# Performance work log

Measured on AMD Instinct MI355X. Metric: run time of the kernel, lower is better.

Reference implementation:

```python
import math
import jax, jax.numpy as jnp
from jax import lax

D_MODEL = 1024
BATCH = 4
SEQ = 8192
DEPTH = 2

GRID_W = 64
CTX_LEN = 256
N_BRANCH = 4
BRANCH_WIDTH = 256
POOL_WIDTH = 256
POOL_GROUPS = 4
POOL_GROUP_DIM = POOL_WIDTH // POOL_GROUPS
POOL_WINDOWS = (2, 4, 8, 16)
NA_HEADS = 4
NA_HEAD_DIM = 64
NA_WIDTH = NA_HEADS * NA_HEAD_DIM
NA_ROWS = 8
NA_COLS = 16
DIFF_HEADS = 4
DIFF_HEAD_DIM = 32
DIFF_QK_WIDTH = DIFF_HEADS * 2 * DIFF_HEAD_DIM
DIFF_V_WIDTH = DIFF_HEADS * 2 * DIFF_HEAD_DIM
MLA_HEADS = 4
MLA_NOPE_DIM = 64
MLA_ROPE_DIM = 32
MLA_V_DIM = 64
MLA_Q_RANK = 256
MLA_KV_RANK = 128
FFN_HIDDEN = 2816
N_ADA = 9
ROPE_BASE = 10000.0
Q_BLOCK = 128
NORM_EPS = 1e-6
NEG_INF = -1e30
MIX_SPLITS = (POOL_WIDTH, NA_WIDTH, NA_WIDTH, NA_WIDTH, DIFF_QK_WIDTH, DIFF_QK_WIDTH, DIFF_V_WIDTH, MLA_Q_RANK, MLA_KV_RANK, MLA_ROPE_DIM, N_BRANCH * D_MODEL)
MIX_IN_WIDTH = sum(MIX_SPLITS)


def rmsnorm(x, g):
    xf = x.astype(jnp.float32)
    y = xf * lax.rsqrt(jnp.mean(xf * xf, axis=-1, keepdims=True) + NORM_EPS)
    return (y * g.astype(jnp.float32)).astype(x.dtype)


def modulate(xn, shift, scale):
    return xn * (1 + scale) + shift


def swiglu(x, w_in, w_out):
    a, b = jnp.split(x @ w_in, 2, axis=-1)
    return (jax.nn.silu(a) * b) @ w_out


def split_heads(t, h):
    b, n, _ = t.shape
    return t.reshape(b, n, h, -1).transpose(0, 2, 1, 3)


def merge_heads(t):
    b, h, n, d = t.shape
    return t.transpose(0, 2, 1, 3).reshape(b, n, h * d)


def split_mix(proj):
    points, acc = [], 0
    for w in MIX_SPLITS[:-1]:
        acc += w
        points.append(acc)
    return jnp.split(proj, points, axis=-1)


def rope_tables(n, rot_dim):
    t = jnp.arange(n, dtype=jnp.int32)
    pos = jnp.stack([t // GRID_W, t % GRID_W], axis=0).astype(jnp.float32)
    half = rot_dim // 2
    inv = ROPE_BASE ** (-jnp.arange(0, half, 2, dtype=jnp.float32) / half)
    ang = pos[:, :, None] * inv
    return jnp.cos(ang), jnp.sin(ang)


def apply_axial_rope(x, cos, sin):
    half = x.shape[-1] // 2
    quarter = half // 2
    outs = []
    for a in range(2):
        xa = x[..., a * half:(a + 1) * half].astype(jnp.float32)
        x1, x2 = xa[..., :quarter], xa[..., quarter:]
        outs.append(x1 * cos[a] - x2 * sin[a])
        outs.append(x1 * sin[a] + x2 * cos[a])
    return jnp.concatenate(outs, axis=-1).astype(x.dtype)


def sweep_query_blocks(fn, q, axis):
    n = q.shape[axis]
    nb = n // Q_BLOCK
    qb = q.reshape(q.shape[:axis] + (nb, Q_BLOCK) + q.shape[axis + 1:])
    qb = jnp.moveaxis(qb, axis, 0)
    out = lax.map(fn, qb)
    out = jnp.moveaxis(out, 0, 2)
    return out.reshape(out.shape[:2] + (n, out.shape[-1]))


def softmax_attend(q, k, v, scale):
    s = jnp.einsum('bhqd,bhkd->bhqk', q, k).astype(jnp.float32) * scale
    p = jax.nn.softmax(s, axis=-1).astype(v.dtype)
    return jnp.einsum('bhqk,bhkd->bhqd', p, v)


def centred_mean_minus_self(u, w):
    n = u.shape[1]
    cs = jnp.cumsum(u.astype(jnp.float32), axis=1)
    cs = jnp.pad(cs, ((0, 0), (1, 0), (0, 0)))
    i = jnp.arange(n)
    lo = jnp.clip(i - w // 2, 0, n)
    hi = jnp.clip(i - w // 2 + w, 0, n)
    cnt = (hi - lo).astype(jnp.float32)
    mean = (cs[:, hi] - cs[:, lo]) / cnt[None, :, None]
    return mean.astype(u.dtype) - u


def pool_mixer(u, w_grp, scale):
    b, n, _ = u.shape
    ug = u.reshape(b, n, POOL_GROUPS, POOL_GROUP_DIM)
    pooled = jnp.stack([centred_mean_minus_self(ug[:, :, g], w) for g, w in enumerate(POOL_WINDOWS)], axis=2)
    y = jnp.einsum('bngc,gce->bnge', pooled, w_grp).reshape(b, n, POOL_WIDTH)
    return y * scale


def neighbourhood_attention(q, k, v, kc, vc, rpb):
    b, h, n, dh = q.shape
    rows = n // GRID_W
    kr = min(NA_ROWS, rows)
    scale = dh ** -0.5
    r = jnp.arange(rows)
    key_rows = jnp.clip(r - kr // 2, 0, rows - kr)[:, None] + jnp.arange(kr)[None, :]
    j = jnp.arange(GRID_W)
    col_start = jnp.clip(j - NA_COLS // 2, 0, GRID_W - NA_COLS)
    col_ok = (j[None, :] >= col_start[:, None]) & (j[None, :] < col_start[:, None] + NA_COLS)
    dr = key_rows - r[:, None]
    dc = jnp.clip(j[None, :] - j[:, None] + NA_COLS - 1, 0, 2 * NA_COLS - 2)
    bias = jnp.take(rpb[:, dr + NA_ROWS - 1], dc, axis=-1).astype(jnp.float32)
    bias = jnp.where(col_ok, bias, NEG_INF).transpose(0, 1, 3, 2, 4)
    qg = q.reshape(b, h, rows, GRID_W, dh)
    kg = k.reshape(b, h, rows, GRID_W, dh)[:, :, key_rows]
    vg = v.reshape(b, h, rows, GRID_W, dh)[:, :, key_rows]
    s_loc = jnp.einsum('bhrqd,bhrikd->bhrqik', qg, kg).astype(jnp.float32) * scale + bias[None]
    s_ctx = jnp.einsum('bhrqd,bhld->bhrql', qg, kc).astype(jnp.float32) * scale
    n_loc = kr * GRID_W
    s = jnp.concatenate([s_loc.reshape(b, h, rows, GRID_W, n_loc), s_ctx], axis=-1)
    p = jax.nn.softmax(s, axis=-1).astype(v.dtype)
    p_loc = p[..., :n_loc].reshape(b, h, rows, GRID_W, kr, GRID_W)
    out = jnp.einsum('bhrqik,bhrikd->bhrqd', p_loc, vg) + jnp.einsum('bhrql,bhld->bhrqd', p[..., n_loc:], vc)
    return out.reshape(b, h, n, dh)


def diff_heads(t):
    b, n, _ = t.shape
    return t.reshape(b, n, DIFF_HEADS, 2, DIFF_HEAD_DIM).transpose(0, 2, 3, 1, 4)


def diff_attend(q, k, v, lam):
    s = jnp.einsum('bhcqd,bhckd->bhcqk', q, k).astype(jnp.float32) * DIFF_HEAD_DIM ** -0.5
    p = jax.nn.softmax(s, axis=-1)
    w = (p[:, :, 0] - lam * p[:, :, 1]).astype(v.dtype)
    return jnp.einsum('bhqk,bhke->bhqe', w, v)


def mla_project(qa, kva, kr, lp, rope):
    q = split_heads(rmsnorm(qa, lp['mla_q_norm_g']) @ lp['mla_w_qb'], MLA_HEADS)
    kv = split_heads(rmsnorm(kva, lp['mla_kv_norm_g']) @ lp['mla_w_kvb'], MLA_HEADS)
    q_nope, q_rope = q[..., :MLA_NOPE_DIM], q[..., MLA_NOPE_DIM:]
    k_nope, v = kv[..., :MLA_NOPE_DIM], kv[..., MLA_NOPE_DIM:]
    kr = kr[:, None]
    if rope is not None:
        q_rope = apply_axial_rope(q_rope, *rope)
        kr = apply_axial_rope(kr, *rope)
    q = jnp.concatenate([q_nope, q_rope], axis=-1)
    k = jnp.concatenate([k_nope, jnp.broadcast_to(kr, k_nope.shape[:-1] + (MLA_ROPE_DIM,))], axis=-1)
    return q, k, v


def merge_branches(ys, gate, w_branch, w_out):
    b, n, _ = gate.shape
    g = jax.nn.sigmoid(gate).reshape(b, n, N_BRANCH, D_MODEL)
    merged = g[:, :, 0] * (ys[0] @ w_branch[0])
    for i in range(1, N_BRANCH):
        merged = merged + g[:, :, i] * (ys[i] @ w_branch[i])
    return merged @ w_out


def token_mixing(u, uc, lp, lam_init, rope_diff, rope_mla, ctx_out):
    (a_pool, a_nq, a_nk, a_nv, a_dq, a_dk, a_dv, a_mq, a_mkv, a_mkr, a_gate) = split_mix(u @ lp['mix_w_in'])
    (c_pool, c_nq, c_nk, c_nv, c_dq, c_dk, c_dv, c_mq, c_mkv, c_mkr, c_gate) = split_mix(uc @ lp['mix_w_in'])
    y_pool = pool_mixer(a_pool, lp['pool_w'], lp['pool_scale'])
    nk_c, nv_c = split_heads(c_nk, NA_HEADS), split_heads(c_nv, NA_HEADS)
    y_na = merge_heads(neighbourhood_attention(split_heads(a_nq, NA_HEADS), split_heads(a_nk, NA_HEADS), split_heads(a_nv, NA_HEADS), nk_c, nv_c, lp['na_rpb']))
    dl = lp['diff_lambda'].astype(jnp.float32)
    lam = jnp.exp(jnp.sum(dl[0] * dl[1])) - jnp.exp(jnp.sum(dl[2] * dl[3])) + lam_init
    dq = apply_axial_rope(diff_heads(a_dq), *rope_diff)
    dk = apply_axial_rope(diff_heads(a_dk), *rope_diff)
    dv = split_heads(a_dv, DIFF_HEADS)
    dq_c, dk_c, dv_c = diff_heads(c_dq), diff_heads(c_dk), split_heads(c_dv, DIFF_HEADS)
    dk_all = jnp.concatenate([dk, dk_c], axis=3)
    dv_all = jnp.concatenate([dv, dv_c], axis=2)
    d_out = sweep_query_blocks(lambda qb: diff_attend(qb, dk_all, dv_all, lam), dq, axis=3)
    def diff_post(o):
        return merge_heads(rmsnorm(o, lp['diff_subln_g']) * (1.0 - lam_init))
    y_diff = diff_post(d_out)
    mla_scale = (MLA_NOPE_DIM + MLA_ROPE_DIM) ** -0.5
    mq, mk, mv = mla_project(a_mq, a_mkv, a_mkr, lp, rope_mla)
    mq_c, mk_c, mv_c = mla_project(c_mq, c_mkv, c_mkr, lp, None)
    mk_all = jnp.concatenate([mk, mk_c], axis=2)
    mv_all = jnp.concatenate([mv, mv_c], axis=2)
    y_mla = merge_heads(sweep_query_blocks(lambda qb: softmax_attend(qb, mk_all, mv_all, mla_scale), mq, axis=2))
    y = merge_branches([y_pool, y_na, y_diff, y_mla], a_gate, lp['branch_w_out'], lp['mix_w_out'])
    if not ctx_out:
        return y, None
    yc_pool = pool_mixer(c_pool, lp['pool_w'], lp['pool_scale'])
    yc_na = merge_heads(softmax_attend(split_heads(c_nq, NA_HEADS), nk_c, nv_c, NA_HEAD_DIM ** -0.5))
    yc_diff = diff_post(diff_attend(dq_c, dk_c, dv_c, lam))
    yc_mla = merge_heads(softmax_attend(mq_c, mk_c, mv_c, mla_scale))
    yc = merge_branches([yc_pool, yc_na, yc_diff, yc_mla], c_gate, lp['branch_w_out'], lp['mix_w_out'])
    return y, yc


def trunk_layer(h, hc, ada_lat, ada_ctx, lp, lam_init, rope_diff, rope_mla, ctx_out):
    m = jnp.split(ada_lat[:, None, :], N_ADA, axis=-1)
    mc = jnp.split(ada_ctx[None, :], N_ADA, axis=-1)

    def ffn_update(t, mod, sub, ffn_idx):
        tn = modulate(rmsnorm(t, lp['norm_g'][sub]), mod[3 * sub], mod[3 * sub + 1])
        return t + 0.5 * mod[3 * sub + 2] * swiglu(tn, lp['ffn_w_in'][ffn_idx], lp['ffn_w_out'][ffn_idx])

    h = ffn_update(h, m, 0, 0)
    hc = ffn_update(hc, mc, 0, 0)
    u = modulate(rmsnorm(h, lp['norm_g'][1]), m[3], m[4])
    uc = modulate(rmsnorm(hc, lp['norm_g'][1]), mc[3], mc[4])
    y, yc = token_mixing(u, uc, lp, lam_init, rope_diff, rope_mla, ctx_out)
    h = h + m[5] * y
    h = ffn_update(h, m, 2, 1)
    if ctx_out:
        hc = hc + mc[5] * yc
        hc = ffn_update(hc, mc, 2, 1)
    return h, hc


def setup_inputs(seed: int = 0) -> dict:
    key = jax.random.key(seed)
# ... rest of the reference not shown
```

## Files before the change

### kernel.hip

```cpp
#include <hip/hip_runtime.h>
#include <hip/hip_cooperative_groups.h>
#include <cstdio>
namespace cg = cooperative_groups;

#define LAS __attribute__((address_space(3)))
typedef unsigned short bf16_t;
typedef short bf16x8 __attribute__((ext_vector_type(8)));
typedef short s16x4 __attribute__((ext_vector_type(4)));
typedef float f32x4 __attribute__((ext_vector_type(4)));
typedef float f32x16 __attribute__((ext_vector_type(16)));
typedef unsigned u32x4 __attribute__((ext_vector_type(4)));
typedef unsigned u32x2 __attribute__((ext_vector_type(2)));

#ifndef PROBE_MASK
#define PROBE_MASK 0
#endif
#ifndef N_LAUNCH_MODE
#define N_LAUNCH_MODE 1
#endif

constexpr int RL = 32768, RA = 33792, FH = 2816;
constexpr int PJW = 2304;
constexpr int C_NQ = 256, C_NK = 512, C_NV = 768, C_DQ = 1024, C_DK = 1280, C_DV = 1536, C_MQ = 1792, C_MKV = 2048, C_MKR = 2176;
constexpr float LOG2E = 1.4426950408889634f;
// ... 102 lines not shown
__device__ __forceinline__ int lds_byte(int r, int c) { const int st = (r >> 4) * 2 + (c >> 5), rr = r & 15, cc = c & 31, ob = rr * 64 + cc * 2; return st * 1024 + (ob ^ (((ob >> 9) & 1) << 5)); }
__device__ __forceinline__ void stage_rc(int b, int& R, int& C) { const int st = b / 1024, sb = b % 1024, swz = sb ^ (((sb >> 9) & 1) << 5); R = (st >> 1) * 16 + swz / 64; C = (st & 1) * 32 + (swz % 64) / 2; }
__device__ __forceinline__ int perm32(int rho) { const int n = rho >> 4, i = rho & 15; return 8 * (i >> 2) + 4 * n + (i & 3); }
struct Unit { int pm, pn; };
struct Gemm { const bf16_t* A; const bf16_t* Bt; int M, N, K, lda, ldb; };
struct StaticOrder {
    int nM, nN, nwg, G, c;
    __device__ void init(int M, int N, int G_, int c_) { nM = M / BM; nN = N / BM; nwg = nM * nN; G = G_; c = c_; }
    __device__ bool next(int i, Unit& u) const {
        const long L = (long)i * G + c; if (L >= nwg) return false;
        int wgid = (int)L; { const int q = nwg / NXCD, r = nwg % NXCD, xcd = wgid % NXCD, off = wgid / NXCD; wgid = (xcd < r ? xcd * (q + 1) : r * (q + 1) + (xcd - r) * q) + off; }
        const int nig = WGM * nN, gid = wgid / nig, fm = gid * WGM, gsz = (nM - fm) < WGM ? (nM - fm) : WGM;
        u.pm = fm + ((wgid % nig) % gsz); u.pn = (wgid % nig) / gsz; return true;
    }
};

template <class Epi>
__device__ __forceinline__ void gemm_phase(LAS unsigned char* lds, const Gemm g, const StaticOrder& S, const Epi& E) {
    const int tid = opaque_tid(), wid = __builtin_amdgcn_readfirstlane(tid >> 6), lane = tid & 63, wr = wid >> 2, wc = wid & 3, fr = lane & 15, fq = lane >> 4;
    const int K = g.K, nt = K / BK;
    unsigned voffA[2], voffB[2];
#pragma unroll
    for (int i = 0; i < 2; ++i) { int R, C; stage_rc(tid * 16 + i * 8192, R, C); const int Rb = Epi::PERM ? ((R & ~31) + perm32(R & 31)) : R;
        voffA[i] = (unsigned)(R * g.lda + C) * 2u; voffB[i] = (unsigned)(Rb * g.ldb + C) * 2u; }
    const size_t kstep = (size_t)(BK * 2);
    const size_t hstepA = (size_t)HALF * g.lda * 2, hstepB = (size_t)HALF * g.ldb * 2;
    const size_t tstepA = 2 * hstepA, tstepB = 2 * hstepB;
    const unsigned ldsw = (unsigned)wid * 1024u;
    const int aoff = lds_byte(wr * 64 + fr, fq * 8), boff = lds_byte(wc * 32 + fr, fq * 8);
#define PG8_SA(b, h) (((b) * 2 + (h)) * HTB)
#define PG8_SB(b, h) ((4 + (b) * 2 + (h)) * HTB)
#define PG8_STAGE(bufoff, gbase, voff) do { _Pragma("unroll") for (int _i = 0; _i < 2; ++_i) \
        __builtin_amdgcn_global_load_lds((const unsigned*)((const char*)(gbase) + (voff)[_i]), (LAS unsigned*)(lds + (bufoff) + ldsw + _i * 8192), 16, 0, 0); } while (0)
#define PG8_LDA(dst, b, h) do { _Pragma("unroll") for (int m = 0; m < 4; ++m) _Pragma("unroll") for (int k = 0; k < 2; ++k) dst[m][k] = *(const LAS bf16x8*)(lds + PG8_SA(b, h) + aoff + m * 2048 + k * 1024); } while (0)
#define PG8_LDB(dst, b, h) do { _Pragma("unroll") for (int n = 0; n < 2; ++n) _Pragma("unroll") for (int k = 0; k < 2; ++k) dst[n][k] = *(const LAS bf16x8*)(lds + PG8_SB(b, h) + boff + n * 2048 + k * 1024); } while (0)
#define PG8_MMA(ai, bj, At, Bt) do { __builtin_amdgcn_s_setprio(1); _Pragma("unroll") for (int m = 0; m < 4; ++m) _Pragma("unroll") for (int n = 0; n < 2; ++n) _Pragma("unroll") for (int k = 0; k < 2; ++k) \
        acc[ai][bj][m][n] = __builtin_amdgcn_mfma_f32_16x16x32_bf16(Bt[n][k], At[m][k], acc[ai][bj][m][n], 0, 0, 0); __builtin_amdgcn_s_setprio(0); } while (0)
#define PG8_WAIT_V(n) asm volatile("s_waitcnt vmcnt(" #n ")" ::: "memory")
#define PG8_WAIT_L(n) asm volatile("s_waitcnt lgkmcnt(" #n ")" ::: "memory")
#define PG8_BAR __builtin_amdgcn_s_barrier()
#define PG8_SCHED __builtin_amdgcn_sched_barrier(0)
    Unit cur, nxt; int ui = 0;
    if (!S.next(0, cur)) return;
    f32x4 acc[2][2][4][2];
#pragma unroll
    for (int a = 0; a < 2; ++a)
#pragma unroll
        for (int b = 0; b < 2; ++b)
#pragma unroll
            for (int m = 0; m < 4; ++m)
#pragma unroll
                for (int n = 0; n < 2; ++n) acc[a][b][m][n] = (f32x4){0.f, 0.f, 0.f, 0.f};
    bf16x8 At[4][2], B0[2][2], B1[2][2];
    const char* cA = (const char*)g.A + (size_t)cur.pm * tstepA; const char* cB = (const char*)g.Bt + (size_t)cur.pn * tstepB;
    PG8_STAGE(PG8_SB(0, 0), cB, voffB); PG8_STAGE(PG8_SA(0, 0), cA, voffA); PG8_STAGE(PG8_SB(0, 1), cB + hstepB, voffB); PG8_STAGE(PG8_SA(0, 1), cA + hstepA, voffA);
    if (wr == 1) PG8_BAR;
    PG8_WAIT_V(4); PG8_BAR;
    PG8_STAGE(PG8_SB(1, 0), cB + kstep, voffB); PG8_STAGE(PG8_SA(1, 0), cA + kstep, voffA); PG8_STAGE(PG8_SB(1, 1), cB + hstepB + kstep, voffB);
    PG8_WAIT_V(6); PG8_BAR;
    for (;;) {
        const bool has_next = S.next(ui + 1, nxt);
        const char* nA = has_next ? (const char*)g.A + (size_t)nxt.pm * tstepA : cA; const char* nB = has_next ? (const char*)g.Bt + (size_t)nxt.pn * tstepB : cB;
        for (int t = 0; t < nt; t += 2) {
            const bool last = (t == nt - 2);
            const char* a1 = cA + (size_t)(t + 1) * kstep;
            const char* a2 = last ? nA : cA + (size_t)(t + 2) * kstep; const char* b2 = last ? nB : cB + (size_t)(t + 2) * kstep;
            const char* a3 = a2 + kstep; const char* b3 = b2 + kstep;
            PG8_LDB(B0, 0, 0); PG8_SCHED; PG8_LDA(At, 0, 0); PG8_STAGE(PG8_SA(1, 1), a1 + hstepA, voffA);
            PG8_WAIT_L(8); PG8_BAR; PG8_WAIT_L(0); PG8_MMA(0, 0, At, B0); PG8_BAR; PG8_SCHED;
            PG8_LDB(B1, 0, 1); PG8_STAGE(PG8_SB(0, 0), b2, voffB);
            PG8_BAR; PG8_WAIT_L(0); PG8_MMA(0, 1, At, B1); PG8_BAR;
            PG8_LDA(At, 0, 1); PG8_STAGE(PG8_SA(0, 0), a2, voffA);
            PG8_BAR; PG8_WAIT_L(0); PG8_MMA(1, 0, At, B0); PG8_BAR; PG8_SCHED;
            PG8_STAGE(PG8_SB(0, 1), b2 + hstepB, voffB);
            PG8_WAIT_V(6); PG8_BAR; PG8_MMA(1, 1, At, B1); PG8_BAR;
            PG8_LDB(B0, 1, 0); PG8_SCHED; PG8_LDA(At, 1, 0); PG8_STAGE(PG8_SA(0, 1), a2 + hstepA, voffA);
            PG8_WAIT_L(8); PG8_BAR; PG8_WAIT_L(0); PG8_MMA(0, 0, At, B0); PG8_BAR; PG8_SCHED;
            PG8_LDB(B1, 1, 1); PG8_STAGE(PG8_SB(1, 0), b3, voffB);
            PG8_BAR; PG8_WAIT_L(0); PG8_MMA(0, 1, At, B1); PG8_BAR;
            PG8_LDA(At, 1, 1); PG8_STAGE(PG8_SA(1, 0), a3, voffA);
            PG8_BAR; PG8_WAIT_L(0); PG8_MMA(1, 0, At, B0); PG8_BAR; PG8_SCHED;
            PG8_STAGE(PG8_SB(1, 1), b3 + hstepB, voffB);
            PG8_WAIT_V(6); PG8_BAR; PG8_MMA(1, 1, At, B1); PG8_BAR;
        }
        E(acc, cur, wr, wc, fr, fq);
        if (!has_next) break;
#pragma unroll
        for (int a = 0; a < 2; ++a)
#pragma unroll
            for (int b = 0; b < 2; ++b)
#pragma unroll
                for (int m = 0; m < 4; ++m)
#pragma unroll
                    for (int n = 0; n < 2; ++n) acc[a][b][m][n] = (f32x4){0.f, 0.f, 0.f, 0.f};
        cur = nxt; cA = nA; cB = nB; ++ui;
    }
    PG8_WAIT_V(0);
    if (wr == 0) PG8_BAR;
    PG8_BAR;
#undef PG8_SA
#undef PG8_SB
#undef PG8_STAGE
#undef PG8_LDA
#undef PG8_LDB
#undef PG8_MMA
#undef PG8_WAIT_V
#undef PG8_WAIT_L
#undef PG8_BAR
#undef PG8_SCHED
}
}
using pg8::Unit;

struct EpiSwiglu {
    static constexpr bool PERM = true;
    bf16_t* HID;
    __device__ __forceinline__ void operator()(const f32x4 (&acc)[2][2][4][2], const Unit& u, int wr, int wc, int fr, int fq) const {
        const int row0 = u.pm * 256 + wr * 64 + fr, col0 = u.pn * 128 + wc * 32 + 8 * fq;
#pragma unroll
        for (int ai = 0; ai < 2; ++ai)
#pragma unroll
            for (int m = 0; m < 4; ++m) {
                const int row = row0 + ai * 128 + m * 16;
                float hv[8];
#pragma unroll
                for (int n = 0; n < 2; ++n)
#pragma unroll
                    for (int j = 0; j < 4; ++j) { const float a = acc[ai][0][m][n][j], b = acc[ai][1][m][n][j]; hv[4 * n + j] = a * sigmoidf_(a) * b; }
                u32x4 w; w.x = cvt_pk_bf16(hv[0], hv[1]); w.y = cvt_pk_bf16(hv[2], hv[3]); w.z = cvt_pk_bf16(hv[4], hv[5]); w.w = cvt_pk_bf16(hv[6], hv[7]);
                *(u32x4*)(HID + (size_t)row * FH + col0) = w;
            }
    }
};
struct EpiResid {
    static constexpr bool PERM = false;
    float* Hl; float* Hc; const float* gate; float coef;
    __device__ __forceinline__ void operator()(const f32x4 (&acc)[2][2][4][2], const Unit& u, int wr, int wc, int fr, int fq) const {
        const int row0 = u.pm * 256 + wr * 64 + fr, col0 = u.pn * 256 + wc * 32 + 4 * fq;
#pragma unroll
        for (int ai = 0; ai < 2; ++ai)
#pragma unroll
            for (int m = 0; m < 4; ++m) {
                const int row = row0 + ai * 128 + m * 16;
                float* hp = row < RL ? Hl + (size_t)row * 1024 : Hc + (size_t)(row - RL) * 1024;
                const float* gp = gate + (row < RL ? (row >> 13) : 4) * 9216;
#pragma unroll
                for (int bj = 0; bj < 2; ++bj)
#pragma unroll
                    for (int n = 0; n < 2; ++n) {
                        const int c = col0 + bj * 128 + n * 16;
                        const f32x4 g4 = *(const f32x4*)(gp + c); f32x4 h4 = *(const f32x4*)(hp + c);
                        h4 += (g4 * coef) * acc[ai][bj][m][n];
                        *(f32x4*)(hp + c) = h4;
                    }
            }
    }
};
struct EpiPJ {
    static constexpr bool PERM = true;
    bf16_t* PJ; unsigned char* G8;
    __device__ __forceinline__ void operator()(const f32x4 (&acc)[2][2][4][2], const Unit& u, int wr, int wc, int fr, int fq) const {
        const int row0 = u.pm * 256 + wr * 64 + fr, c0 = wc * 32 + 8 * fq;
        if (u.pn < 9) {
#pragma unroll
            for (int ai = 0; ai < 2; ++ai)
#pragma unroll
                for (int m = 0; m < 4; ++m) {
                    const int row = row0 + ai * 128 + m * 16;
#pragma unroll
                    for (int bj = 0; bj < 2; ++bj) {
                        const f32x4 v0 = acc[ai][bj][m][0], v1 = acc[ai][bj][m][1];
                        u32x4 w; w.x = cvt_pk_bf16(v0[0], v0[1]); w.y = cvt_pk_bf16(v0[2], v0[3]); w.z = cvt_pk_bf16(v1[0], v1[1]); w.w = cvt_pk_bf16(v1[2], v1[3]);
                        *(u32x4*)(PJ + (size_t)row * PJW + u.pn * 256 + bj * 128 + c0) = w;
                    }
                }
        } else {
#pragma unroll
            for (int ai = 0; ai < 2; ++ai)
#pragma unroll
                for (int m = 0; m < 4; ++m) {
                    const int row = row0 + ai * 128 + m * 16;
#pragma unroll
                    for (int bj = 0; bj < 2; ++bj) {
                        unsigned q[8];
#pragma unroll
                        for (int n = 0; n < 2; ++n)
#pragma unroll
                            for (int j = 0; j < 4; ++j) { int v = (int)(sigmoidf_(acc[ai][bj][m][n][j]) * 256.0f); q[4 * n + j] = (unsigned)(v > 255 ? 255 : v); }
                        u32x2 w; w.x = q[0] | (q[1] << 8) | (q[2] << 16) | (q[3] << 24); w.y = q[4] | (q[5] << 8) | (q[6] << 16) | (q[7] << 24);
                        *(u32x2*)(G8 + (size_t)row * 4096 + (u.pn - 9) * 256 + bj * 128 + c0) = w;
                    }
                }
        }
    }
};
struct EpiMLA {
    static constexpr bool PERM = true;
    bf16_t *MQ, *MK, *MV; const float* RSTD; const float2* RT;
    __device__ __forceinline__ void operator()(const f32x4 (&acc)[2][2][4][2], const Unit& u, int wr, int wc, int fr, int fq) const {
        const int row0 = u.pm * 256 + wr * 64 + fr;
#pragma unroll
        for (int bj = 0; bj < 2; ++bj) {
            const int cg0 = u.pn * 256 + bj * 128 + wc * 32;
            if (cg0 >= 896) continue;
#pragma unroll
            for (int ai = 0; ai < 2; ++ai)
#pragma unroll
                for (int m = 0; m < 4; ++m) {
                    __builtin_amdgcn_sched_barrier(0);
                    const int row = row0 + ai * 128 + m * 16;
                    float v[8];
                    if (cg0 < 384) {
                        const float rs = RSTD[row * 2];
#pragma unroll
                        for (int n = 0; n < 2; ++n)
#pragma unroll
                            for (int j = 0; j < 4; ++j) v[4 * n + j] = acc[ai][bj][m][n][j] * rs;
                        const int d0 = cg0 % 96;
                        if (d0 == 64) {
                            const bool lat = row < RL; const int t = row & 8191; const int pos = (fq >> 1) ? (t & 63) : (t >> 6); const bool isx2 = fq & 1;
#pragma unroll
                            for (int e = 0; e < 8; ++e) {
                                const float pr = shflx(v[e], 16);
                                const float2 cs = RT[pos * 8 + e];
                                const float r = isx2 ? (pr * cs.y + v[e] * cs.x) : (v[e] * cs.x - pr * cs.y);
                                v[e] = lat ? r : v[e];
                            }
                        }
                        u32x4 w; w.x = cvt_pk_bf16(v[0], v[1]); w.y = cvt_pk_bf16(v[2], v[3]); w.z = cvt_pk_bf16(v[4], v[5]); w.w = cvt_pk_bf16(v[6], v[7]);
                        *(u32x4*)(MQ + (size_t)row * 384 + cg0 + 8 * fq) = w;
                    } else {
                        const float rs = RSTD[row * 2 + 1];
#pragma unroll
                        for (int n = 0; n < 2; ++n)
#pragma unroll
                            for (int j = 0; j < 4; ++j) v[4 * n + j] = acc[ai][bj][m][n][j] * rs;
                        const int cp = cg0 - 384, hd = cp >> 7, d0 = cp & 127;
                        u32x4 w; w.x = cvt_pk_bf16(v[0], v[1]); w.y = cvt_pk_bf16(v[2], v[3]); w.z = cvt_pk_bf16(v[4], v[5]); w.w = cvt_pk_bf16(v[6], v[7]);
                        if (d0 < 64) *(u32x4*)(MK + (size_t)row * 384 + hd * 96 + d0 + 8 * fq) = w;
                        else *(u32x4*)(MV + (size_t)row * 256 + hd * 64 + (d0 - 64) + 8 * fq) = w;
                    }
                }
        }
    }
};
struct EpiMerge {
    static constexpr bool PERM = true;
    const unsigned char* G8; float* MF; bf16_t* MG; int bi;
    __device__ __forceinline__ void operator()(const f32x4 (&acc)[2][2][4][2], const Unit& u, int wr, int wc, int fr, int fq) const {
        const int row0 = u.pm * 256 + wr * 64 + fr, c0 = u.pn * 256 + wc * 32 + 8 * fq;
#pragma unroll
        for (int ai = 0; ai < 2; ++ai)
#pragma unroll
            for (int m = 0; m < 4; ++m) {
                const int row = row0 + ai * 128 + m * 16;
#pragma unroll
                for (int bj = 0; bj < 2; ++bj) {
                    __builtin_amdgcn_sched_barrier(0);
                    const int c = c0 + bj * 128;
                    const u32x2 gq = *(const u32x2*)(G8 + (size_t)row * 4096 + bi * 1024 + c);
                    float v[8];
#pragma unroll
                    for (int e = 0; e < 8; ++e) { const unsigned q = ((e < 4 ? gq.x : gq.y) >> (8 * (e & 3))) & 255u; v[e] = ((float)q + 0.5f) * (1.0f / 256.0f) * acc[ai][bj][m][e >> 2][e & 3]; }
                    float* mp = MF + (size_t)row * 1024 + c;
                    if (bi > 0) { const f32x4 p0 = *(const f32x4*)mp, p1 = *(const f32x4*)(mp + 4);
#pragma unroll
                        for (int e = 0; e < 4; ++e) { v[e] += p0[e]; v[4 + e] += p1[e]; } }
                    if (bi < 3) { *(f32x4*)mp = (f32x4){v[0], v[1], v[2], v[3]}; *(f32x4*)(mp + 4) = (f32x4){v[4], v[5], v[6], v[7]}; }
                    else { u32x4 w; w.x = cvt_pk_bf16(v[0], v[1]); w.y = cvt_pk_bf16(v[2], v[3]); w.z = cvt_pk_bf16(v[4], v[5]); w.w = cvt_pk_bf16(v[6], v[7]);
                        *(u32x4*)(MG + (size_t)row * 1024 + c) = w; }
                }
            }
    }
};

template <class F>
__device__ __forceinline__ void wt_rows64(bf16_t* dst, int K, F srcval) {
    const int tid_ = opaque_tid(); const int nl = tid_ & 63, kq = tid_ >> 6;
    for (int k0 = kq * 8; k0 < K; k0 += 64) {
        float v[8];
#pragma unroll
        for (int j = 0; j < 8; ++j) v[j] = srcval(nl, k0 + j);
        u32x4 w; w.x = cvt_pk_bf16(v[0], v[1]); w.y = cvt_pk_bf16(v[2], v[3]); w.z = cvt_pk_bf16(v[4], v[5]); w.w = cvt_pk_bf16(v[6], v[7]);
        *(u32x4*)(dst + (size_t)nl * K + k0) = w;
    }
}

__device__ void layer_prep_phase(PK p, int l, LAS unsigned char* lds) {
    unsigned char* ws = p->ws;
    const int nW = 404, nItems = nW + (l == 0 ? 288 + 1 : 0);
    for (int it = opaque_bid(); it < nItems; it += opaque_gdim()) {
        if (it < 176) {
            const int f = it / 88, j = it % 88; const float* src = p->ffn_w_in + ((size_t)(l * 2 + f) * 1024) * 5632;
            bf16_t* dst = (bf16_t*)(ws + OFF_W1) + ((size_t)f * 5632 + j * 64) * 1024;
            wt_rows64(dst, 1024, [&](int nl, int k) { const int np = j * 64 + nl, pn = np >> 8, wi = np & 255; const int col = wi < 128 ? pn * 128 + wi : FH + pn * 128 + (wi - 128); return src[(size_t)k * 5632 + col]; });
        } else if (it < 208) {
            const int q = it - 176, f = q / 16, j = q % 16; const float* src = p->ffn_w_out + ((size_t)(l * 2 + f) * FH) * 1024;
            bf16_t* dst = (bf16_t*)(ws + OFF_W2) + ((size_t)f * 1024 + j * 64) * FH;
            wt_rows64(dst, FH, [&](int nl, int k) { return src[(size_t)k * 1024 + j * 64 + nl]; });
        } else if (it < 308) {
            const int j = it - 208; const float* src = p->mix_w_in + (size_t)l * 1024 * 6304;
            bf16_t* dst = (bf16_t*)(ws + OFF_WM) + (size_t)j * 64 * 1024;
            wt_rows64(dst, 1024, [&](int nl, int k) { const int np = j * 64 + nl; const int col = np < 2208 ? np : (np < 2304 ? -1 : np - 96); return col < 0 ? 0.f : src[(size_t)k * 6304 + col]; });
        } else if (it < 324) {
            const int j = it - 308; const float* src = p->mix_w_out + (size_t)l * 1024 * 1024;
            bf16_t* dst = (bf16_t*)(ws + OFF_WO) + (size_t)j * 64 * 1024;
            wt_rows64(dst, 1024, [&](int nl, int k) { return src[(size_t)k * 1024 + j * 64 + nl]; });
        } else if (it < 372) {
            const int q = it - 324, bi = 1 + q / 16, j = q % 16; const float* src = p->branch_w_out + ((size_t)(l * 4 + bi) * 256) * 1024;
            bf16_t* dst = (bf16_t*)(ws + OFF_WB) + ((size_t)bi * 1024 + j * 64) * 256;
            wt_rows64(dst, 256, [&](int nl, int k) { return src[(size_t)k * 1024 + j * 64 + nl]; });
        } else if (it < 388) {
            const int j = it - 372; const float* wb = p->branch_w_out + ((size_t)(l * 4) * 256) * 1024; const float* pw = p->pool_w + (size_t)l * 4 * 64 * 64; const float* ps = p->pool_scale + l * 256;
            bf16_t* dst = (bf16_t*)(ws + OFF_WB) + (size_t)j * 64 * 256;
            wt_rows64(dst, 256, [&](int nl, int k) { const int gI = k >> 6, n = j * 64 + nl; const float* pr = pw + (size_t)k * 64; float s = 0.f;
                for (int e = 0; e < 64; ++e) s += pr[e] * ps[gI * 64 + e] * wb[(size_t)(gI * 64 + e) * 1024 + n]; return s; });
        } else if (it < 404) {
            const int j = it - 388; const float* wq = p->mla_w_qb + (size_t)l * 256 * 384; const float* wk = p->mla_w_kvb + (size_t)l * 128 * 512;
            const float* gq = p->mla_q_norm_g + l * 256; const float* gk = p->mla_kv_norm_g + l * 128;
            bf16_t* dst = (bf16_t*)(ws + OFF_WL) + (size_t)j * 64 * 384;
            wt_rows64(dst, 384, [&](int nl, int k) { const int n = j * 64 + nl;
                if (n < 384) return k < 256 ? gq[k] * wq[(size_t)k * 384 + n] : 0.f;
                if (n < 896) return k >= 256 ? gk[k - 256] * wk[(size_t)(k - 256) * 512 + (n - 384)] : 0.f;
                return 0.f; });
        } else if (it < 404 + 288) {
            const int q = it - 404, ll = q / 144, cb = q % 144;
            LAS float* sc = (LAS float*)lds;
            LAS float* red = (LAS float*)(lds + 5 * 1024 * 4);
            __syncthreads();
            for (int i = opaque_tid(); i < 5 * 1024; i += 512) { const int r = i >> 10, k = i & 1023; const float cv = r < 4 ? p->c[r * 1024 + k] : p->c_ctx[k]; sc[i] = cv * sigmoidf_(cv); }
            __syncthreads();
            const int jl = opaque_tid() & 63, kg = opaque_tid() >> 6; const int col = cb * 64 + jl;
            const float* wsrc = p->ada_w + (size_t)ll * 1024 * 9216 + col;
            float a0 = 0.f, a1 = 0.f, a2 = 0.f, a3 = 0.f, a4 = 0.f;
            for (int k = kg * 128; k < kg * 128 + 128; ++k) { const float wv = wsrc[(size_t)k * 9216]; a0 += sc[k] * wv; a1 += sc[1024 + k] * wv; a2 += sc[2048 + k] * wv; a3 += sc[3072 + k] * wv; a4 += sc[4096 + k] * wv; }
            red[(kg * 5 + 0) * 64 + jl] = a0; red[(kg * 5 + 1) * 64 + jl] = a1; red[(kg * 5 + 2) * 64 + jl] = a2; red[(kg * 5 + 3) * 64 + jl] = a3; red[(kg * 5 + 4) * 64 + jl] = a4;
            __syncthreads();
            if (opaque_tid() < 320) { const int r = opaque_tid() >> 6; float s = p->ada_b[ll * 9216 + col];
                for (int q2 = 0; q2 < 8; ++q2) s += red[(q2 * 5 + r) * 64 + jl];
                ((float*)(ws + OFF_MOD))[(size_t)(ll * 5 + r) * 9216 + col] = s; }
        } else {
            for (int i = opaque_tid(); i < 1024; i += 512) { const int pos = i >> 3, fi = i & 7; const float inv = exp2f(-(float)fi * 0.125f * 13.287712379549449f); const float ang = (float)pos * inv;
                ((float2*)(ws + OFF_ROPE))[i] = make_float2(cosf(ang), sinf(ang)); }
        }
    }
}

__device__ void norm_mod_phase(const float* srcL, const float* srcC, float* cpyL, float* cpyC, const float* g, const float* mod, bf16_t* TN, int nrows) {
    const int tid_ = opaque_tid(); const int lane = tid_ & 63, gw = opaque_bid() * 8 + (tid_ >> 6), nw = opaque_gdim() * 8;
    for (int row = gw; row < nrows; row += nw) {
        const bool lat = row < RL;
        const float* sp = lat ? srcL + (size_t)row * 1024 : srcC + (size_t)(row - RL) * 1024;
        const float* mp = mod + (lat ? (row >> 13) : 4) * 9216;
        f32x4 v[4]; float ss = 0.f;
#pragma unroll
        for (int j = 0; j < 4; ++j) { v[j] = *(const f32x4*)(sp + 256 * j + 4 * lane); ss += v[j][0] * v[j][0] + v[j][1] * v[j][1] + v[j][2] * v[j][2] + v[j][3] * v[j][3]; }
        if (cpyL) { float* cp = lat ? cpyL + (size_t)row * 1024 : cpyC + (size_t)(row - RL) * 1024;
#pragma unroll
            for (int j = 0; j < 4; ++j) *(f32x4*)(cp + 256 * j + 4 * lane) = v[j]; }
        ss = wave_sum(ss);
        const float rstd = rsqrtf(ss * (1.0f / 1024.0f) + NEPS);
#pragma unroll
        for (int j = 0; j < 4; ++j) {
            const int col = 256 * j + 4 * lane;
            const f32x4 gg = *(const f32x4*)(g + col), sh = *(const f32x4*)(mp + col), sc = *(const f32x4*)(mp + 1024 + col);
            float o[4];
#pragma unroll
            for (int e = 0; e < 4; ++e) o[e] = (v[j][e] * rstd * gg[e]) * (1.0f + sc[e]) + sh[e];
            u32x2 w; w.x = cvt_pk_bf16(o[0], o[1]); w.y = cvt_pk_bf16(o[2], o[3]);
            *(u32x2*)(TN + (size_t)row * 1024 + col) = w;
        }
    }
}
__device__ void final_norm_phase(float* H, const float* g) {
    const int tid_ = opaque_tid(); const int lane = tid_ & 63, gw = opaque_bid() * 8 + (tid_ >> 6), nw = opaque_gdim() * 8;
    for (int row = gw; row < RL; row += nw) {
        float* sp = H + (size_t)row * 1024; f32x4 v[4]; float ss = 0.f;
#pragma unroll
        for (int j = 0; j < 4; ++j) { v[j] = *(const f32x4*)(sp + 256 * j + 4 * lane); ss += v[j][0] * v[j][0] + v[j][1] * v[j][1] + v[j][2] * v[j][2] + v[j][3] * v[j][3]; }
        ss = wave_sum(ss);
        const float rstd = rsqrtf(ss * (1.0f / 1024.0f) + NEPS);
#pragma unroll
        for (int j = 0; j < 4; ++j) { const f32x4 gg = *(const f32x4*)(g + 256 * j + 4 * lane); *(f32x4*)(sp + 256 * j + 4 * lane) = v[j] * rstd * gg; }
    }
}

__device__ void prep_phase(PK p) {
    unsigned char* ws = p->ws;
    bf16_t* PJ = (bf16_t*)(ws + OFF_B); bf16_t* YB = (bf16_t*)(ws + OFF_A); bf16_t* MK = (bf16_t*)(ws + OFF_MK); float* RSTD = (float*)(ws + OFF_RSTD);
    const float2* RT = (const float2*)(ws + OFF_ROPE);
    const int tid_ = opaque_tid(); const int lane = tid_ & 63, gw = opaque_bid() * 8 + (tid_ >> 6), nw = opaque_gdim() * 8;
    for (int row = gw; row < RA; row += nw) {
        const bool lat = row < RL;
        int t, n; if (lat) { t = row & 8191; n = 8192; } else { t = (row - RL) & 255; n = 256; }
        const int sbase = row - t;
        bf16_t* prow = PJ + (size_t)row * PJW;
        {
            const int wdw = 2 << (lane >> 4); const int lo = max(t - wdw / 2, 0), hi = min(t - wdw / 2 + wdw, n);
            float s0 = 0.f, s1 = 0.f, s2 = 0.f, s3 = 0.f;
// ... 154 lines not shown
#undef LOAD_TILE
#undef STORE_TILE
    float inv[NCOMP];
#pragma unroll
    for (int c = 0; c < NCOMP; ++c) { const float lt = lsum[c] + shflx(lsum[c], 32); inv[c] = 1.0f / lt; }
    bf16_t* op = (bf16_t*)(ws + OFF_A) + qrow * 1024 + outoff;
    if (MODE == 1) {
        const float li1 = lam * inv[NCOMP - 1]; float ss = 0.f;
#pragma unroll
        for (int dt = 0; dt < 2; ++dt)
#pragma unroll
            for (int r = 0; r < 16; ++r) { const float o = O[0][dt][r] * inv[0] - li1 * O[NCOMP - 1][dt][r]; O[0][dt][r] = o; ss += o * o; }
        ss += shflx(ss, 32);
        const float rstd = rsqrtf(ss * (1.0f / 64.0f) + NEPS) * (1.0f - lam_init);
        const float* sg = p->diff_subln_g + l * 64;
#pragma unroll
        for (int dt = 0; dt < 2; ++dt)
#pragma unroll
            for (int rq = 0; rq < 4; ++rq) { const int dv = 32 * dt + 8 * rq + 4 * g; const f32x4 gg = *(const f32x4*)(sg + dv);
                u32x2 wv; wv.x = cvt_pk_bf16(O[0][dt][4 * rq] * rstd * gg[0], O[0][dt][4 * rq + 1] * rstd * gg[1]); wv.y = cvt_pk_bf16(O[0][dt][4 * rq + 2] * rstd * gg[2], O[0][dt][4 * rq + 3] * rstd * gg[3]);
                *(u32x2*)(op + dv) = wv; }
    } else {
#pragma unroll
        for (int dt = 0; dt < 2; ++dt)
#pragma unroll
            for (int rq = 0; rq < 4; ++rq) { const int dv = 32 * dt + 8 * rq + 4 * g;
                u32x2 wv; wv.x = cvt_pk_bf16(O[0][dt][4 * rq] * inv[0], O[0][dt][4 * rq + 1] * inv[0]); wv.y = cvt_pk_bf16(O[0][dt][4 * rq + 2] * inv[0], O[0][dt][4 * rq + 3] * inv[0]);
                *(u32x2*)(op + dv) = wv; }
    }
}

__device__ void attn_phase(PK p, int l, LAS unsigned char* lds) {
    const float lam_init = (l == 0) ? 0.2f : 0.35550906759502f;
    const float* dl = p->diff_lambda + l * 128;
    float d01 = 0.f, d23 = 0.f;
    for (int i = 0; i < 32; ++i) { d01 += dl[i] * dl[32 + i]; d23 += dl[64 + i] * dl[96 + i]; }
    const float lam = expf(d01) - expf(d23) + lam_init;
    const int nItems = 1536 + (l == 0 ? 48 : 0);
    for (int it = opaque_bid(); it < nItems; it += opaque_gdim()) {
        if (it < 1536) {
            const int ty = it >> 9, idx = it & 511, b = idx >> 7, h = (idx >> 5) & 3, qb = idx & 31;
            if (ty == 0) attn_item<1>(p, l, lds, b, h, qb, false, lam, lam_init);
            else if (ty == 1) attn_item<2>(p, l, lds, b, h, qb, false, lam, lam_init);
            else attn_item<0>(p, l, lds, b, h, qb, false, lam, lam_init);
        } else {
            const int idx = it - 1536, ty = idx >> 4, b = (idx >> 2) & 3, h = idx & 3;
            if (ty == 0) attn_item<1>(p, l, lds, b, h, 0, true, lam, lam_init);
            else if (ty == 1) attn_item<2>(p, l, lds, b, h, 0, true, lam, lam_init);
            else attn_item<0>(p, l, lds, b, h, 0, true, lam, lam_init);
        }
    }
}

constexpr int PH_PER_LAYER = 14, N_PHASES = 2 * PH_PER_LAYER + 1;

__device__ __forceinline__ void run_phase(PK p, int ph, LAS unsigned char* lds, float rcoef) {
    unsigned char* ws = p->ws;
    pg8::StaticOrder S;
    if (ph == N_PHASES - 1) { final_norm_phase(p->out, p->final_norm_g); return; }
    int l = ph / PH_PER_LAYER; const int q = ph % PH_PER_LAYER;
#define OPQL asm volatile("" : "+s"(l))
#define HC ((float*)(ws + OFF_HC))
#define MOD ((const float*)(ws + OFF_MOD) + (size_t)l * 5 * 9216)
#define TN ((bf16_t*)(ws + OFF_A))
#define HID ((bf16_t*)(ws + OFF_B))
#define Mlate ((l == 0) ? RA : RL)
    switch (q) {
    case 0: OPQL; layer_prep_phase(p, l, lds); break;
    case 1: OPQL; if (l == 0) norm_mod_phase(p->x, p->ctx, p->out, HC, p->norm_g + (l * 3 + 0) * 1024, MOD, TN, RA);
            else norm_mod_phase(p->out, HC, nullptr, nullptr, p->norm_g + (l * 3 + 0) * 1024, MOD, TN, RA); break;
    case 2: case 12: { OPQL; const int f = (q == 2) ? 0 : 1; const int M = (q == 2) ? RA : Mlate;
        pg8::Gemm g{TN, (const bf16_t*)(ws + OFF_W1) + (size_t)f * 5632 * 1024, M, 5632, 1024, 1024, 1024}; S.init(M, 5632, opaque_gdim(), opaque_bid());
        EpiSwiglu E{HID}; pg8::gemm_phase(lds, g, S, E); } break;
    case 3: case 13: { OPQL; const int f = (q == 3) ? 0 : 1; const int M = (q == 3) ? RA : Mlate;
        pg8::Gemm g{HID, (const bf16_t*)(ws + OFF_W2) + (size_t)f * 1024 * FH, M, 1024, FH, FH, FH}; S.init(M, 1024, opaque_gdim(), opaque_bid());
        EpiResid E{p->out, HC, MOD + (q == 3 ? 2 : 8) * 1024, 0.5f * rcoef}; pg8::gemm_phase(lds, g, S, E); } break;
    case 4: OPQL; norm_mod_phase(p->out, HC, nullptr, nullptr, p->norm_g + (l * 3 + 1) * 1024, MOD + 3 * 1024, TN, RA); break;
    case 5: { OPQL; pg8::Gemm g{TN, (const bf16_t*)(ws + OFF_WM), RA, 6400, 1024, 1024, 1024}; S.init(RA, 6400, opaque_gdim(), opaque_bid());
        EpiPJ E{(bf16_t*)(ws + OFF_B), ws + OFF_C}; pg8::gemm_phase(lds, g, S, E); } break;
    case 6: prep_phase(p); break;
    case 7: { OPQL; pg8::Gemm g{(const bf16_t*)(ws + OFF_B) + C_MQ, (const bf16_t*)(ws + OFF_WL), RA, 1024, 384, PJW, 384}; S.init(RA, 1024, opaque_gdim(), opaque_bid());
        EpiMLA E{(bf16_t*)(ws + OFF_D), (bf16_t*)(ws + OFF_MK), (bf16_t*)(ws + OFF_MV), (const float*)(ws + OFF_RSTD), (const float2*)(ws + OFF_ROPE)}; pg8::gemm_phase(lds, g, S, E); } break;
    case 8: OPQL; attn_phase(p, l, lds); break;
    case 9: { OPQL; S.init(Mlate, 1024, opaque_gdim(), opaque_bid());
        for (int bi = 0; bi < 4; ++bi) {
            pg8::Gemm g{(const bf16_t*)(ws + OFF_A) + bi * 256, (const bf16_t*)(ws + OFF_WB) + (size_t)bi * 1024 * 256, Mlate, 1024, 256, 1024, 256};
            EpiMerge E{ws + OFF_C, (float*)(ws + OFF_B), (bf16_t*)(ws + OFF_D), bi}; pg8::gemm_phase(lds, g, S, E); } } break;
    case 10: { OPQL; pg8::Gemm g{(const bf16_t*)(ws + OFF_D), (const bf16_t*)(ws + OFF_WO), Mlate, 1024, 1024, 1024, 1024}; S.init(Mlate, 1024, opaque_gdim(), opaque_bid());
        EpiResid E{p->out, HC, MOD + 5 * 1024, rcoef}; pg8::gemm_phase(lds, g, S, E); } break;
    case 11: OPQL; norm_mod_phase(p->out, HC, nullptr, nullptr, p->norm_g + (l * 3 + 2) * 1024, MOD + 6 * 1024, TN, Mlate); break;
    }
#undef OPQL
#undef HC
#undef MOD
#undef TN
#undef HID
#undef Mlate
}

__global__ void __launch_bounds__(512, 2) fwd_megakernel(Params p) {
    extern __shared__ __attribute__((aligned(16))) unsigned char shm[];
    LAS unsigned char* lds = (LAS unsigned char*)shm;
#if N_LAUNCH_MODE == 1
    cg::grid_group grid = cg::this_grid();
    const int ph_lo = p.ph_lo, ph_hi = p.ph_hi;
    volatile LAS unsigned* st = (volatile LAS unsigned*)(lds + pg8::STAGE_BYTES);
    unsigned* bar = (unsigned*)(p.ws + OFF_BAR);
    if (opaque_tid() < 4) st[opaque_tid()] = 0u;
    if (opaque_bid() == 0) for (int i = opaque_tid(); i < XCD_BAR_WORDS; i += 512) bar[i] = 0u;
    __syncthreads();
    for (int ph = ph_lo; ph < ph_hi; ++ph) {
        const int qq = ph % PH_PER_LAYER;
        const int nrep = (PROBE_MASK && ph < N_PHASES - 1 && qq != 6 && ((PROBE_MASK >> qq) & 1)) ? 2 : 1;
        for (int rep = 0; rep < nrep; ++rep) {
            PK pk = (PK)__builtin_amdgcn_kernarg_segment_ptr();
            asm volatile("" : "+s"(pk));
            run_phase(pk, ph, lds, rep ? 0.0f : 1.0f);
            if (ph == ph_lo && rep == 0) { grid.sync(); xcd_barrier_post(bar); }
            else if (ph + 1 < ph_hi || rep + 1 < nrep) xcd_barrier(bar, st);
        }
    }
#else
    const int ph_lo = p.ph_lo, ph_hi = p.ph_hi;
    for (int ph = ph_lo; ph < ph_hi; ++ph) { PK pk = (PK)__builtin_amdgcn_kernarg_segment_ptr(); asm volatile("" : "+s"(pk)); run_phase(pk, ph, lds, 1.0f); }
#endif
}

extern "C" void kernel_launch(void* const* d_in, const int* in_sizes, int n_in, void* d_out, int out_size, void* d_ws, size_t ws_size, hipStream_t stream) {
    constexpr int LDS_BYTES = pg8::STAGE_BYTES + 16;
    static int grid_blocks = 0;
    if (grid_blocks == 0) {
        if (n_in != 22 || ws_size < WS_END) { fprintf(stderr, "kernel_launch: unexpected inputs (n_in %d, ws %zu < %zu)\n", n_in, ws_size, (size_t)WS_END); grid_blocks = -1; return; }
        int dev = 0, cus = 0, per_cu = 0;
        hipGetDevice(&dev); hipDeviceGetAttribute(&cus, hipDeviceAttributeMultiprocessorCount, dev);
        if (hipFuncSetAttribute((const void*)fwd_megakernel, hipFuncAttributeMaxDynamicSharedMemorySize, LDS_BYTES) != hipSuccess) { fprintf(stderr, "hipFuncSetAttribute failed\n"); grid_blocks = -1; return; }
        if (hipOccupancyMaxActiveBlocksPerMultiprocessor(&per_cu, (const void*)fwd_megakernel, 512, LDS_BYTES) != hipSuccess || per_cu < 1) per_cu = 1;
        (void)hipGetLastError();
        grid_blocks = cus * 1;
    }
    if (grid_blocks < 0) return;
    Params hp{};
    const float** pp = (const float**)&hp;
    for (int i = 0; i < 22; ++i) pp[i] = (const float*)d_in[i];
    hp.out = (float*)d_out; hp.ws = (unsigned char*)d_ws;
#if N_LAUNCH_MODE == 1
    hp.ph_lo = 0; hp.ph_hi = N_PHASES;
    void* args[] = {&hp};
    hipError_t e = hipLaunchCooperativeKernel((const void*)fwd_megakernel, dim3(grid_blocks), dim3(512), args, LDS_BYTES, stream);
    if (e != hipSuccess) fprintf(stderr, "cooperative launch failed: %s (grid %d)\n", hipGetErrorString(e), grid_blocks);
#else
    for (int ph = 0; ph < N_PHASES; ++ph) { hp.ph_lo = ph; hp.ph_hi = ph + 1; hipLaunchKernelGGL(fwd_megakernel, dim3(grid_blocks), dim3(512), LDS_BYTES, stream, hp); }
#endif
}
```

Before: 8.044 ms.

## Fuse four branch-output GEMMs into one K=1024 GEMM with in-loop gate rescaling

```diff
diff --git a/kernel.hip b/kernel.hip
--- a/kernel.hip
+++ b/kernel.hip
@@ -208,6 +208,7 @@
             PG8_BAR; PG8_WAIT_L(0); PG8_MMA(1, 0, At, B0); PG8_BAR; PG8_SCHED;
             PG8_STAGE(PG8_SB(1, 1), b3 + hstepB, voffB);
             PG8_WAIT_V(6); PG8_BAR; PG8_MMA(1, 1, At, B1); PG8_BAR;
+            if constexpr (Epi::HOOK) { if ((((t + 2) & 3) == 0) && !last) E.hook(acc, cur, (t + 2) >> 2, wr, wc, fr, fq); }
         }
         E(acc, cur, wr, wc, fr, fq);
         if (!has_next) break;
@@ -239,6 +240,7 @@
 using pg8::Unit;
 
 struct EpiSwiglu {
+    static constexpr bool HOOK = false;
     static constexpr bool PERM = true;
     bf16_t* HID;
     __device__ __forceinline__ void operator()(const f32x4 (&acc)[2][2][4][2], const Unit& u, int wr, int wc, int fr, int fq) const {
@@ -259,6 +261,7 @@
     }
 };
 struct EpiResid {
+    static constexpr bool HOOK = false;
     static constexpr bool PERM = false;
     float* Hl; float* Hc; const float* gate; float coef;
     __device__ __forceinline__ void operator()(const f32x4 (&acc)[2][2][4][2], const Unit& u, int wr, int wc, int fr, int fq) const {
@@ -283,6 +286,7 @@
     }
 };
 struct EpiPJ {
+    static constexpr bool HOOK = false;
     static constexpr bool PERM = true;
     bf16_t* PJ; unsigned char* G8;
     __device__ __forceinline__ void operator()(const f32x4 (&acc)[2][2][4][2], const Unit& u, int wr, int wc, int fr, int fq) const {
@@ -321,6 +325,7 @@
     }
 };
 struct EpiMLA {
+    static constexpr bool HOOK = false;
     static constexpr bool PERM = true;
     bf16_t *MQ, *MK, *MV; const float* RSTD; const float2* RT;
     __device__ __forceinline__ void operator()(const f32x4 (&acc)[2][2][4][2], const Unit& u, int wr, int wc, int fr, int fq) const {
@@ -371,8 +376,26 @@
     }
 };
 struct EpiMerge {
-    static constexpr bool PERM = true;
-    const unsigned char* G8; float* MF; bf16_t* MG; int bi;
+    static constexpr bool PERM = true, HOOK = true;
+    const unsigned char* G8; bf16_t* MG;
+    __device__ __forceinline__ void hook(f32x4 (&acc)[2][2][4][2], const Unit& u, int nb, int wr, int wc, int fr, int fq) const {
+        const int row0 = u.pm * 256 + wr * 64 + fr, c0 = u.pn * 256 + wc * 32 + 8 * fq;
+#pragma unroll
+        for (int ai = 0; ai < 2; ++ai)
+#pragma unroll
+            for (int m = 0; m < 4; ++m) {
+                const int row = row0 + ai * 128 + m * 16;
+#pragma unroll
+                for (int bj = 0; bj < 2; ++bj) {
+                    __builtin_amdgcn_sched_barrier(0);
+                    const unsigned char* gp = G8 + (size_t)row * 4096 + nb * 1024 + c0 + bj * 128;
+                    const u32x2 ga = *(const u32x2*)(gp - 1024), gb = *(const u32x2*)gp;
+#pragma unroll
+                    for (int e = 0; e < 8; ++e) { const unsigned qa = ((e < 4 ? ga.x : ga.y) >> (8 * (e & 3))) & 255u, qb = ((e < 4 ? gb.x : gb.y) >> (8 * (e & 3))) & 255u;
+                        acc[ai][bj][m][e >> 2][e & 3] *= ((float)qa + 0.5f) * fast_rcp((float)qb + 0.5f); }
+                }
+            }
+    }
     __device__ __forceinline__ void operator()(const f32x4 (&acc)[2][2][4][2], const Unit& u, int wr, int wc, int fr, int fq) const {
         const int row0 = u.pm * 256 + wr * 64 + fr, c0 = u.pn * 256 + wc * 32 + 8 * fq;
 #pragma unroll
@@ -384,31 +407,27 @@
                 for (int bj = 0; bj < 2; ++bj) {
                     __builtin_amdgcn_sched_barrier(0);
                     const int c = c0 + bj * 128;
-                    const u32x2 gq = *(const u32x2*)(G8 + (size_t)row * 4096 + bi * 1024 + c);
+                    const u32x2 gq = *(const u32x2*)(G8 + (size_t)row * 4096 + 3 * 1024 + c);
                     float v[8];
 #pragma unroll
                     for (int e = 0; e < 8; ++e) { const unsigned q = ((e < 4 ? gq.x : gq.y) >> (8 * (e & 3))) & 255u; v[e] = ((float)q + 0.5f) * (1.0f / 256.0f) * acc[ai][bj][m][e >> 2][e & 3]; }
-                    float* mp = MF + (size_t)row * 1024 + c;
-                    if (bi > 0) { const f32x4 p0 = *(const f32x4*)mp, p1 = *(const f32x4*)(mp + 4);
-#pragma unroll
-                        for (int e = 0; e < 4; ++e) { v[e] += p0[e]; v[4 + e] += p1[e]; } }
-                    if (bi < 3) { *(f32x4*)mp = (f32x4){v[0], v[1], v[2], v[3]}; *(f32x4*)(mp + 4) = (f32x4){v[4], v[5], v[6], v[7]}; }
-                    else { u32x4 w; w.x = cvt_pk_bf16(v[0], v[1]); w.y = cvt_pk_bf16(v[2], v[3]); w.z = cvt_pk_bf16(v[4], v[5]); w.w = cvt_pk_bf16(v[6], v[7]);
-                        *(u32x4*)(MG + (size_t)row * 1024 + c) = w; }
+                    u32x4 w; w.x = cvt_pk_bf16(v[0], v[1]); w.y = cvt_pk_bf16(v[2], v[3]); w.z = cvt_pk_bf16(v[4], v[5]); w.w = cvt_pk_bf16(v[6], v[7]);
+                    *(u32x4*)(MG + (size_t)row * 1024 + c) = w;
                 }
             }
     }
 };
 
 template <class F>
-__device__ __forceinline__ void wt_rows64(bf16_t* dst, int K, F srcval) {
+__device__ __forceinline__ void wt_rows64(bf16_t* dst, int K, F srcval, int ldd = 0) {
+    if (ldd == 0) ldd = K;
     const int tid_ = opaque_tid(); const int nl = tid_ & 63, kq = tid_ >> 6;
     for (int k0 = kq * 8; k0 < K; k0 += 64) {
         float v[8];
 #pragma unroll
         for (int j = 0; j < 8; ++j) v[j] = srcval(nl, k0 + j);
         u32x4 w; w.x = cvt_pk_bf16(v[0], v[1]); w.y = cvt_pk_bf16(v[2], v[3]); w.z = cvt_pk_bf16(v[4], v[5]); w.w = cvt_pk_bf16(v[6], v[7]);
-        *(u32x4*)(dst + (size_t)nl * K + k0) = w;
+        *(u32x4*)(dst + (size_t)nl * ldd + k0) = w;
     }
 }
 
@@ -434,13 +453,13 @@
             wt_rows64(dst, 1024, [&](int nl, int k) { return src[(size_t)k * 1024 + j * 64 + nl]; });
         } else if (it < 372) {
             const int q = it - 324, bi = 1 + q / 16, j = q % 16; const float* src = p->branch_w_out + ((size_t)(l * 4 + bi) * 256) * 1024;
-            bf16_t* dst = (bf16_t*)(ws + OFF_WB) + ((size_t)bi * 1024 + j * 64) * 256;
-            wt_rows64(dst, 256, [&](int nl, int k) { return src[(size_t)k * 1024 + j * 64 + nl]; });
+            bf16_t* dst = (bf16_t*)(ws + OFF_WB) + (size_t)j * 64 * 1024 + bi * 256;
+            wt_rows64(dst, 256, [&](int nl, int k) { return src[(size_t)k * 1024 + j * 64 + nl]; }, 1024);
         } else if (it < 388) {
             const int j = it - 372; const float* wb = p->branch_w_out + ((size_t)(l * 4) * 256) * 1024; const float* pw = p->pool_w + (size_t)l * 4 * 64 * 64; const float* ps = p->pool_scale + l * 256;
-            bf16_t* dst = (bf16_t*)(ws + OFF_WB) + (size_t)j * 64 * 256;
+            bf16_t* dst = (bf16_t*)(ws + OFF_WB) + (size_t)j * 64 * 1024;
             wt_rows64(dst, 256, [&](int nl, int k) { const int gI = k >> 6, n = j * 64 + nl; const float* pr = pw + (size_t)k * 64; float s = 0.f;
-                for (int e = 0; e < 64; ++e) s += pr[e] * ps[gI * 64 + e] * wb[(size_t)(gI * 64 + e) * 1024 + n]; return s; });
+                for (int e = 0; e < 64; ++e) s += pr[e] * ps[gI * 64 + e] * wb[(size_t)(gI * 64 + e) * 1024 + n]; return s; }, 1024);
         } else if (it < 404) {
             const int j = it - 388; const float* wq = p->mla_w_qb + (size_t)l * 256 * 384; const float* wk = p->mla_w_kvb + (size_t)l * 128 * 512;
             const float* gq = p->mla_q_norm_g + l * 256; const float* gk = p->mla_kv_norm_g + l * 128;
@@ -761,10 +780,8 @@
     case 7: { OPQL; pg8::Gemm g{(const bf16_t*)(ws + OFF_B) + C_MQ, (const bf16_t*)(ws + OFF_WL), RA, 1024, 384, PJW, 384}; S.init(RA, 1024, opaque_gdim(), opaque_bid());
         EpiMLA E{(bf16_t*)(ws + OFF_D), (bf16_t*)(ws + OFF_MK), (bf16_t*)(ws + OFF_MV), (const float*)(ws + OFF_RSTD), (const float2*)(ws + OFF_ROPE)}; pg8::gemm_phase(lds, g, S, E); } break;
     case 8: OPQL; attn_phase(p, l, lds); break;
-    case 9: { OPQL; S.init(Mlate, 1024, opaque_gdim(), opaque_bid());
-        for (int bi = 0; bi < 4; ++bi) {
-            pg8::Gemm g{(const bf16_t*)(ws + OFF_A) + bi * 256, (const bf16_t*)(ws + OFF_WB) + (size_t)bi * 1024 * 256, Mlate, 1024, 256, 1024, 256};
-            EpiMerge E{ws + OFF_C, (float*)(ws + OFF_B), (bf16_t*)(ws + OFF_D), bi}; pg8::gemm_phase(lds, g, S, E); } } break;
+    case 9: { OPQL; pg8::Gemm g{(const bf16_t*)(ws + OFF_A), (const bf16_t*)(ws + OFF_WB), Mlate, 1024, 1024, 1024, 1024}; S.init(Mlate, 1024, opaque_gdim(), opaque_bid());
+        EpiMerge E{ws + OFF_C, (bf16_t*)(ws + OFF_D)}; pg8::gemm_phase(lds, g, S, E); } break;
     case 10: { OPQL; pg8::Gemm g{(const bf16_t*)(ws + OFF_D), (const bf16_t*)(ws + OFF_WO), Mlate, 1024, 1024, 1024, 1024}; S.init(Mlate, 1024, opaque_gdim(), opaque_bid());
         EpiResid E{p->out, HC, MOD + 5 * 1024, rcoef}; pg8::gemm_phase(lds, g, S, E); } break;
     case 11: OPQL; norm_mod_phase(p->out, HC, nullptr, nullptr, p->norm_g + (l * 3 + 2) * 1024, MOD + 6 * 1024, TN, Mlate); break;
```

Result: faster. 7.754 ms (-3.6%).
